# Performance work log

Hardware: AMD Instinct MI355X
Metric: run time of the kernel (lower is better)

Reference implementation:

```python
import math
import jax
import jax.numpy as jnp
from jax import lax

D_MODEL = 1024
BATCH = 4
SEQ = 8192
DEPTH = 4
DEC_BATCH = 16
DEC_SEQ = 16
PAST_LEN = 2048

CHUNK = 64
N_MIXERS = 2
N_GDN = (DEPTH + 1) // 2
N_DIFF = DEPTH // 2
RMS_EPS = 1e-6
F32 = jnp.float32

GDN_HEADS = 8
GDN_DK = 128
GDN_DV = 128
GDN_QK_WIDTH = GDN_HEADS * GDN_DK
GDN_WIDTH = GDN_HEADS * GDN_DV
CONV_WIDTH = 4
GDN_CONV_CH = 2 * GDN_QK_WIDTH + GDN_WIDTH
GDN_IN = GDN_CONV_CH + GDN_WIDTH + 2 * GDN_HEADS

DIFF_HEADS = 8
DIFF_QK_DIM = 64
DIFF_V_DIM = 2 * DIFF_QK_DIM
DIFF_QK_WIDTH = DIFF_HEADS * 2 * DIFF_QK_DIM
DIFF_WIDTH = DIFF_HEADS * DIFF_V_DIM
DIFF_IN = 2 * DIFF_QK_WIDTH + 2 * DIFF_WIDTH
Q_BLOCK = 128
ROPE_THETA = 10000.0


def rmsnorm(x, w):
    xf = x.astype(F32)
    y = xf * lax.rsqrt(jnp.mean(xf * xf, axis=-1, keepdims=True) + RMS_EPS)
    return (y * w.astype(F32)).astype(x.dtype)


def l2norm(x):
    return x * lax.rsqrt(jnp.sum(x * x, axis=-1, keepdims=True) + 1e-6)


def rope(x, pos):
    half = x.shape[-1] // 2
    inv = 1.0 / (ROPE_THETA ** (jnp.arange(half, dtype=F32) / half))
    ang = pos.astype(F32)[:, None] * inv[None, :]
    cos = jnp.cos(ang)[None, :, None, :]
    sin = jnp.sin(ang)[None, :, None, :]
    xf = x.astype(F32)
    x1, x2 = xf[..., :half], xf[..., half:]
    return jnp.concatenate([x1 * cos - x2 * sin, x2 * cos + x1 * sin], axis=-1).astype(x.dtype)


def causal_conv(u, buf, w):
    T = u.shape[1]
    full = jnp.concatenate([buf, u], axis=1)
    y = full[:, 0:T] * w[0]
    for j in range(1, CONV_WIDTH):
        y = y + full[:, j:j + T] * w[j]
    return jax.nn.silu(y), full[:, -(CONV_WIDTH - 1):]


def gdn_chunked(q, k, v, g, beta, s0, chunk):
    B, T, H, _ = q.shape
    dv = v.shape[-1]
    n = T // chunk

    def blocks(a):
        return jnp.swapaxes(a.reshape((B, n, chunk, H) + a.shape[3:]), 2, 3)

    q, k, v, g, beta = blocks(q), blocks(k), blocks(v), blocks(g), blocks(beta)
    G = jnp.cumsum(g, axis=-1)
    idx = jnp.arange(chunk)
    incl = idx[:, None] >= idx[None, :]
    strict = idx[:, None] > idx[None, :]
    decay = jnp.exp(jnp.where(incl, G[..., :, None] - G[..., None, :], -jnp.inf))
    kb = k * beta[..., None]
    A = jnp.where(strict, jnp.einsum("bnhid,bnhjd->bnhij", kb, k) * decay, 0.0)
    eye = jnp.eye(chunk, dtype=q.dtype)
    rhs = jnp.concatenate([v * beta[..., None], kb * jnp.exp(G)[..., None]], axis=-1)
    sol = lax.linalg.triangular_solve(eye + A, rhs, left_side=True, lower=True, unit_diagonal=True)
    u_intra, w = sol[..., :dv], sol[..., dv:]
    qk = jnp.einsum("bnhid,bnhjd->bnhij", q, k) * decay
    qg = q * jnp.exp(G)[..., None]
    kd = k * jnp.exp(G[..., -1:] - G)[..., None]
    g_last = jnp.exp(G[..., -1])

    def step(s, xs):
        u_i, w_i, qk_i, qg_i, kd_i, gl_i = xs
        u = u_i - jnp.einsum("bhcd,bhde->bhce", w_i, s)
        o = jnp.einsum("bhcd,bhde->bhce", qg_i, s) + jnp.einsum("bhij,bhje->bhie", qk_i, u)
        s = s * gl_i[..., None, None] + jnp.einsum("bhcd,bhce->bhde", kd_i, u)
        return s, o

    xs = (jnp.moveaxis(u_intra, 1, 0), jnp.moveaxis(w, 1, 0), jnp.moveaxis(qk, 1, 0),
          jnp.moveaxis(qg, 1, 0), jnp.moveaxis(kd, 1, 0), jnp.moveaxis(g_last, 1, 0))
    s_final, o = lax.scan(step, s0, xs)
    o = jnp.swapaxes(jnp.moveaxis(o, 0, 1), 2, 3).reshape(B, T, H, dv)
    return o, s_final


def gdn_mixer(h, conv_buf, s0, w_in, conv_w, a_log, dt_bias, o_norm, w_out):
    B, T, _ = h.shape
    proj = h @ w_in
    i1 = GDN_CONV_CH
    i2 = i1 + GDN_WIDTH
    i3 = i2 + GDN_HEADS
    qkv, z, a, b = proj[..., :i1], proj[..., i1:i2], proj[..., i2:i3], proj[..., i3:]
    qkv_c, new_buf = causal_conv(qkv, conv_buf, conv_w)
    qkv_c = qkv_c.astype(F32)
    q = l2norm(qkv_c[..., :GDN_QK_WIDTH].reshape(B, T, GDN_HEADS, GDN_DK)) * (GDN_DK ** -0.5)
    k = l2norm(qkv_c[..., GDN_QK_WIDTH:2 * GDN_QK_WIDTH].reshape(B, T, GDN_HEADS, GDN_DK))
    v = qkv_c[..., 2 * GDN_QK_WIDTH:].reshape(B, T, GDN_HEADS, GDN_DV)
    g = -jnp.exp(a_log.astype(F32)) * jax.nn.softplus(a.astype(F32) + dt_bias.astype(F32))
    beta = jax.nn.sigmoid(b.astype(F32))
    o, s_new = gdn_chunked(q, k, v, g, beta, s0.astype(F32), min(CHUNK, T))
    o = rmsnorm(o, o_norm) * jax.nn.silu(z.astype(F32).reshape(B, T, GDN_HEADS, GDN_DV))
    y = o.reshape(B, T, GDN_WIDTH).astype(h.dtype) @ w_out
    return y, new_buf, s_new.astype(s0.dtype)


def diff_project(h, w_in, pos):
    B, T, _ = h.shape
    proj = h @ w_in
    i1 = DIFF_QK_WIDTH
    i2 = 2 * DIFF_QK_WIDTH
    i3 = i2 + DIFF_WIDTH
    q = rope(proj[..., :i1].reshape(B, T, 2 * DIFF_HEADS, DIFF_QK_DIM), pos)
    k = rope(proj[..., i1:i2].reshape(B, T, 2 * DIFF_HEADS, DIFF_QK_DIM), pos)
    q = q.reshape(B, T, DIFF_HEADS, 2, DIFF_QK_DIM)
    k = k.reshape(B, T, DIFF_HEADS, 2, DIFF_QK_DIM)
    v = proj[..., i2:i3].reshape(B, T, DIFF_HEADS, DIFF_V_DIM)
    z = proj[..., i3:]
    return q, k, v, z


def diff_lambda(lq1, lk1, lq2, lk2, lam_init):
    return (jnp.exp(jnp.sum(lq1.astype(F32) * lk1.astype(F32)))
            - jnp.exp(jnp.sum(lq2.astype(F32) * lk2.astype(F32))) + lam_init)


def diff_attend(q, k, v, lam, mask):
    s = jnp.einsum("bqhcd,bkhcd->bhcqk", q.astype(F32) * (DIFF_QK_DIM ** -0.5), k.astype(F32))
    if mask is not None:
        s = jnp.where(mask, s, -jnp.inf)
    p = jax.nn.softmax(s, axis=-1)
    a = p[:, :, 0] - lam * p[:, :, 1]
    return jnp.einsum("bhqk,bkhe->bqhe", a, v.astype(F32))


def diff_attend_prompt(q, k, v, lam):
    B, T = q.shape[:2]
    nb = T // Q_BLOCK
    qb = jnp.swapaxes(q.reshape(B, nb, Q_BLOCK, DIFF_HEADS, 2, DIFF_QK_DIM), 0, 1)
    key_chunk = jnp.arange(T) // CHUNK

    def block(args):
        q_blk, bi = args
        q_chunk = (bi * Q_BLOCK + jnp.arange(Q_BLOCK)) // CHUNK
        mask = key_chunk[None, :] <= q_chunk[:, None]
        return diff_attend(q_blk, k, v, lam, mask)

    o = lax.map(block, (qb, jnp.arange(nb)))
    return jnp.swapaxes(o, 0, 1).reshape(B, T, DIFF_HEADS, DIFF_V_DIM)


def diff_output(o, z, subln, lam_init, w_out, dtype):
    B, T = o.shape[:2]
    o = rmsnorm(o, subln) * (1.0 - lam_init)
    o = o.reshape(B, T, DIFF_WIDTH) * jax.nn.silu(z.astype(F32))
    return o.astype(dtype) @ w_out


def trunk(x, c, pos, conv_bufs, gdn_states, past_k, past_v, p):
    B, T, _ = x.shape
    c_act = jax.nn.silu(c.astype(F32))
    states, convs, ks, vs = [], [], [], []
    for i in range(DEPTH):
        j = i // N_MIXERS
        ada = c_act @ p["w_ada"][i].astype(F32) + p["b_ada"][i].astype(F32)
        shift, scale, gate = jnp.split(ada[:, None, :], 3, axis=-1)
        h = (rmsnorm(x, p["norm_pre"][i]).astype(F32) * (1.0 + scale) + shift).astype(x.dtype)
        if i % N_MIXERS == 0:
            out, buf, st = gdn_mixer(h, conv_bufs[j], gdn_states[j], p["w_in_gdn"][j], p["conv_gdn"][j],
                                     p["a_log_gdn"][j], p["dt_bias_gdn"][j], p["onorm_gdn"][j],
                                     p["w_out_gdn"][j])
            convs.append(buf)
            states.append(st)
        else:
            lam_init = 0.8 - 0.6 * math.exp(-0.3 * i)
            lam = diff_lambda(p["lam_q1"][j], p["lam_k1"][j], p["lam_q2"][j], p["lam_k2"][j], lam_init)
            q, k, v, z = diff_project(h, p["w_in_diff"][j], pos)
            if past_k is None:
                o = diff_attend_prompt(q, k, v, lam)
            else:
                k_all = jnp.concatenate([past_k[j].reshape(B, -1, DIFF_HEADS, 2, DIFF_QK_DIM), k], axis=1)
                v_all = jnp.concatenate([past_v[j], v], axis=1)
                o = diff_attend(q, k_all, v_all, lam, None)
            out = diff_output(o, z, p["subln_diff"][j], lam_init, p["w_out_diff"][j], x.dtype)
            ks.append(k.reshape(B, T, DIFF_HEADS, 2 * DIFF_QK_DIM))
            vs.append(v)
        x = x + (gate * rmsnorm(out, p["norm_post"][i]).astype(F32)).astype(x.dtype)
    return x, jnp.stack(states), jnp.stack(convs), jnp.stack(ks), jnp.stack(vs)


def setup_inputs(seed: int = 0) -> dict:
    key = jax.random.key(seed)
    ks = iter(jax.random.split(key, 32))

    def nrm(shape, s=1.0):
        return jax.random.normal(next(ks), shape, F32) * s

    def unif(shape, lo, hi):
        return jax.random.uniform(next(ks), shape, F32, lo, hi)

    dt = jnp.exp(unif((N_GDN, GDN_HEADS), math.log(1e-3), math.log(1e-1)))
    return {
        "x_prompt": nrm((BATCH, SEQ, D_MODEL)),
        "x_sample": nrm((DEC_BATCH, DEC_SEQ, D_MODEL)),
        "c_prompt": nrm((BATCH, D_MODEL)),
        "c_sample": nrm((DEC_BATCH, D_MODEL)),
        "state_gdn": nrm((N_GDN, DEC_BATCH, GDN_HEADS, GDN_DK, GDN_DV), 0.1),
        "cache_conv": nrm((N_GDN, DEC_BATCH, CONV_WIDTH - 1, GDN_CONV_CH)),
        "cache_k": nrm((N_DIFF, DEC_BATCH, PAST_LEN, DIFF_HEADS, 2 * DIFF_QK_DIM)),
        "cache_v": nrm((N_DIFF, DEC_BATCH, PAST_LEN, DIFF_HEADS, DIFF_V_DIM)),
        "norm_pre": 1.0 + nrm((DEPTH, D_MODEL), 0.02),
        "norm_post": 1.0 + nrm((DEPTH, D_MODEL), 0.02),
        "w_ada": nrm((DEPTH, D_MODEL, 3 * D_MODEL), 0.5 * D_MODEL ** -0.5),
        "b_ada": nrm((DEPTH, 3 * D_MODEL), 0.02),
        "w_in_gdn": nrm((N_GDN, D_MODEL, GDN_IN), D_MODEL ** -0.5),
        "conv_gdn": nrm((N_GDN, CONV_WIDTH, GDN_CONV_CH), CONV_WIDTH ** -0.5),
        "a_log_gdn": jnp.log(unif((N_GDN, GDN_HEADS), 1.0, 16.0)),
        "dt_bias_gdn": dt + jnp.log(-jnp.expm1(-dt)),
        "onorm_gdn": 1.0 + nrm((N_GDN, GDN_DV), 0.02),
        "w_out_gdn": nrm((N_GDN, GDN_WIDTH, D_MODEL), GDN_WIDTH ** -0.5),
        "w_in_diff": nrm((N_DIFF, D_MODEL, DIFF_IN), D_MODEL ** -0.5),
        "lam_q1": nrm((N_DIFF, DIFF_QK_DIM), 0.1),
        "lam_k1": nrm((N_DIFF, DIFF_QK_DIM), 0.1),
        "lam_q2": nrm((N_DIFF, DIFF_QK_DIM), 0.1),
        "lam_k2": nrm((N_DIFF, DIFF_QK_DIM), 0.1),
        "subln_diff": 1.0 + nrm((N_DIFF, DIFF_V_DIM), 0.02),
        "w_out_diff": nrm((N_DIFF, DIFF_WIDTH, D_MODEL), DIFF_WIDTH ** -0.5),
    }


# ... rest of the reference not shown
```

## Files before the change

kernel.hip:

```cpp
#include <hip/hip_runtime.h>
#include <hip/hip_cooperative_groups.h>
#include <cstdio>
namespace cg = cooperative_groups;

#define DI __device__ __forceinline__
#define LAS __attribute__((address_space(3)))
typedef unsigned short bf16_t;
typedef short bf16x8 __attribute__((ext_vector_type(8)));
typedef short s16x4 __attribute__((ext_vector_type(4)));
typedef float f32x2 __attribute__((ext_vector_type(2)));
typedef float f32x4 __attribute__((ext_vector_type(4)));
typedef float f32x16 __attribute__((ext_vector_type(16)));
typedef unsigned u32x2 __attribute__((ext_vector_type(2)));
typedef unsigned u32x4 __attribute__((ext_vector_type(4)));
typedef __bf16 bf16x2_t __attribute__((ext_vector_type(2)));

#define REP_G1 1
#define REP_SCAN 1
#define REP_ATTN 1
#define REP_GIN 1
#define REP_GOUT 1
#define REP_PREP 1
DI int opaque_i(int v) { asm volatile("" : "+s"(v)); return v; }
constexpr int D = 1024, TP = 8192, BP = 4, BS = 16, TS = 16, PAST = 2048;
// ... 9 lines not shown
constexpr size_t OFF_STP = (size_t)M * D;
constexpr size_t OFF_CVP = OFF_STP + 2ull * 4 * 8 * 128 * 128;
constexpr size_t OFF_KP = OFF_CVP + 2ull * 4 * 3 * 3072;
constexpr size_t OFF_VP = OFF_KP + 2ull * MP * 1024;
constexpr size_t OFF_STS = OFF_VP + 2ull * MP * 1024;
constexpr size_t OFF_CVS = OFF_STS + 2ull * 16 * 8 * 128 * 128;
constexpr size_t OFF_KSO = OFF_CVS + 2ull * 16 * 3 * 3072;
constexpr size_t OFF_VSO = OFF_KSO + 2ull * MS * 1024;

constexpr size_t WS_WING = 0;
constexpr size_t WS_WOUTG = WS_WING + 2ull * 4096 * 1024 * 2;
constexpr size_t WS_WIND = WS_WOUTG + 2ull * 1024 * 1024 * 2;
constexpr size_t WS_WOUTD = WS_WIND + 2ull * 4096 * 1024 * 2;
constexpr size_t WS_ADA = WS_WOUTD + 2ull * 1024 * 1024 * 2;
constexpr size_t WS_ROPE = WS_ADA + 4ull * NB * 3072 * 4;
constexpr size_t WS_AB = WS_ROPE + 8208ull * 64 * 4;
constexpr size_t WS_GL = WS_AB + (size_t)M * 16 * 4;
constexpr size_t WS_HBUF = WS_GL + 32768;
constexpr size_t WS_ORAW = WS_HBUF + (size_t)M * 1024 * 2;
constexpr size_t WS_PROJ = WS_ORAW + 256;
constexpr size_t WS_R1 = WS_PROJ + (size_t)M * 4096 * 2;
constexpr size_t WS_KS = WS_R1;
constexpr size_t WS_VS = WS_KS + 16ull * KSROWS * 1024 * 2;
constexpr size_t WS_END = WS_R1 + (size_t)NITEM * ITEM_BYTES;

constexpr int LDS_BYTES = 131072;

struct Params { const float* in[25]; float* out; unsigned char* ws; };

DI float bf2f(bf16_t v) { return __uint_as_float(((unsigned)v) << 16); }
DI unsigned pk2(float a, float b) { f32x2 v = {a, b}; bf16x2_t r = __builtin_convertvector(v, bf16x2_t); return __builtin_bit_cast(unsigned, r); }
DI bf16_t f2bf(float a) { return (bf16_t)(pk2(a, 0.f) & 0xffffu); }
template <int CTRL> DI float dppf(float v) { return __builtin_bit_cast(float, __builtin_amdgcn_update_dpp(0, __builtin_bit_cast(int, v), CTRL, 0xf, 0xf, true)); }
DI float row_sum16(float v) { v += dppf<0x128>(v); v += dppf<0x124>(v); v += dppf<0x122>(v); v += dppf<0x121>(v); return v; }
DI float wave_sum(float v) { v = row_sum16(v); v += __shfl_xor(v, 16); v += __shfl_xor(v, 32); return v; }
DI float readlane_f(float v, int l) { return __builtin_bit_cast(float, __builtin_amdgcn_readlane(__builtin_bit_cast(int, v), l)); }
DI float siluf(float x) { return x / (1.f + __expf(-x)); }
DI int ppos(int idx) { const int d5 = idx & 31; return (idx & ~31) | (((d5 >> 2) & 3) << 3) | ((d5 >> 4) << 2) | (d5 & 3); }
DI int perm64(int ls) { return (ls & 15) | (((ls >> 4) & 1) << 5) | (((ls >> 5) & 1) << 4); }
DI void unpack8(const u32x4 v, float (&o)[8]) {
#pragma unroll
    for (int i = 0; i < 4; ++i) { o[2 * i] = __uint_as_float(v[i] << 16); o[2 * i + 1] = __uint_as_float(v[i] & 0xffff0000u); }
}
DI void g2l16(const void* gptr, unsigned lds_addr) {
    asm volatile("s_mov_b32 m0, %1\n\ts_nop 0\n\tglobal_load_lds_dwordx4 %0, off" :: "v"(gptr), "s"(lds_addr) : "memory", "m0");
}
// ... 121 lines not shown
        for (int ai = 0; ai < 2; ++ai)
#pragma unroll
            for (int m = 0; m < 4; ++m) {
                const int r = row0 + ai * 128 + m * 16;
                bf16_t* rowp = proj + (size_t)r * NPROJ + col0;
                bool tail; float* cp;
                if (r < MP) { const int t = r & (TP - 1), b = r >> 13; tail = t >= TP - 3; cp = conv_p + (size_t)(b * 3 + (t - (TP - 3))) * 3072; }
                else { const int rs = r - MP, t = rs & 15, b = rs >> 4; tail = t >= TS - 3; cp = conv_s + (size_t)(b * 3 + (t - (TS - 3))) * 3072; }
#pragma unroll
                for (int bj = 0; bj < 2; ++bj)
#pragma unroll
                    for (int n = 0; n < 2; ++n) {
                        const f32x4 v = acc[ai][bj][m][n];
                        u32x2 w; w.x = pk2(v[0], v[1]); w.y = pk2(v[2], v[3]);
                        *(u32x2*)(rowp + bj * 128 + n * 16) = w;
                        const int c = col0 + bj * 128 + n * 16;
                        if (tail && c < 3072) *(f32x4*)(cp + c) = v;
                    }
            }
    }
};

struct EpiDiffIn {
    bf16_t* proj; float* k_p; float* v_p; float* k_s; float* v_s; bf16_t* ks; bf16_t* vs; const float* rope;
    DI void operator()(const f32x4 (&acc)[2][2][4][2], const pg8::Unit& u, int wr, int wc, int fr, int fq) const {
        const int part = u.pn >> 2;
        const int row0 = u.pm * 256 + wr * 64 + fr;
        const int d0 = 16 * (wc & 1) + 4 * fq;
        const int cbase = u.pn * 256 + 64 * (wc >> 1) + d0;
#pragma unroll
        for (int ai = 0; ai < 2; ++ai)
#pragma unroll
            for (int m = 0; m < 4; ++m) {
                const int r = row0 + ai * 128 + m * 16;
                const int rs = r - MP;
                const int pidx = (r < MP) ? (r & (TP - 1)) : (TP + (rs & 15));
                f32x4 cs = {1.f, 1.f, 1.f, 1.f}, sn = {0.f, 0.f, 0.f, 0.f};
                if (part < 2) { cs = *(const f32x4*)(rope + (size_t)pidx * 64 + d0); sn = *(const f32x4*)(rope + (size_t)pidx * 64 + 32 + d0); }
#pragma unroll
                for (int bj = 0; bj < 2; ++bj) {
                    const f32x4 x1 = acc[ai][bj][m][0], x2 = acc[ai][bj][m][1];
                    f32x4 y1 = x1 * cs - x2 * sn, y2 = x2 * cs + x1 * sn;
                    const int col = cbase + bj * 128;
                    bf16_t* pp = proj + (size_t)r * NPROJ + col;
                    if (part == 0) { y1 *= QSCALE; y2 *= QSCALE; }
                    u32x2 w1, w2; w1.x = pk2(y1[0], y1[1]); w1.y = pk2(y1[2], y1[3]); w2.x = pk2(y2[0], y2[1]); w2.y = pk2(y2[2], y2[3]);
                    *(u32x2*)pp = w1; *(u32x2*)(pp + 32) = w2;
                    if (part == 1 || part == 2) {
                        const int cc = col - part * 1024;
                        float* op; bf16_t* sp = nullptr;
                        if (r < MP) op = (part == 1 ? k_p : v_p) + (size_t)r * 1024 + cc;
                        else { op = (part == 1 ? k_s : v_s) + (size_t)rs * 1024 + cc;
                               sp = (part == 1 ? ks : vs) + ((size_t)(rs >> 4) * KSROWS + PAST + (rs & 15)) * 1024 + cc; }
                        *(f32x4*)op = y1; *(f32x4*)(op + 32) = y2;
                        if (sp) { *(u32x2*)sp = w1; *(u32x2*)(sp + 32) = w2; }
                    }
                }
            }
    }
};

struct EpiOut {
    float* C;
    DI void operator()(const f32x4 (&acc)[2][2][4][2], const pg8::Unit& u, int wr, int wc, int fr, int fq) const {
        const int row0 = u.pm * 256 + wr * 64 + fr, col0 = u.pn * 256 + wc * 32 + 4 * fq;
#pragma unroll
        for (int ai = 0; ai < 2; ++ai)
#pragma unroll
            for (int m = 0; m < 4; ++m) {
                float* rowp = C + (size_t)(row0 + ai * 128 + m * 16) * 1024 + col0;
#pragma unroll
                for (int bj = 0; bj < 2; ++bj)
#pragma unroll
                    for (int n = 0; n < 2; ++n) *(f32x4*)(rowp + bj * 128 + n * 16) = acc[ai][bj][m][n];
            }
    }
};

// ... 145 lines not shown
            if (gdn) {
                float mine = 0.f;
#pragma unroll
                for (int c = 0; c < 16; ++c) {
                    float a = 0.f;
#pragma unroll
                    for (int q = 0; q < 4; ++q) { const f32x4 w4 = *(const LAS f32x4*)(wab + c * 1024 + 4 * (lane + 64 * q)); a += hv[q][0] * w4[0] + hv[q][1] * w4[1] + hv[q][2] * w4[2] + hv[q][3] * w4[3]; }
                    a = row_sum16(a);
                    if ((lane & 15) == c) mine = a;
                }
                mine += __shfl_xor(mine, 16); mine += __shfl_xor(mine, 32);
                if (lane < 16) AB[(size_t)r * 16 + lane] = mine;
            }
        }
    }
    if (layer < 4 && (layer & 1)) {
        const float* ck = P.in[6] + (size_t)j * 16 * PAST * 1024;
        const float* cv = P.in[7] + (size_t)j * 16 * PAST * 1024;
        bf16_t* KS = (bf16_t*)(ws + WS_KS); bf16_t* VS = (bf16_t*)(ws + WS_VS);
        const size_t nun = (size_t)16 * PAST * 128;
        for (size_t u = (size_t)blockIdx.x * 512 + tid; u < 2 * nun; u += (size_t)G * 512) {
            const bool isv = u >= nun; const size_t uu = isv ? u - nun : u;
            const size_t b = uu / ((size_t)PAST * 128), rem = uu % ((size_t)PAST * 128);
            const float* sp = (isv ? cv : ck) + uu * 8;
            const f32x4 a = *(const f32x4*)sp, c = *(const f32x4*)(sp + 4);
            u32x4 w; w.x = pk2(a[0], a[1]); w.y = pk2(a[2], a[3]); w.z = pk2(c[0], c[1]); w.w = pk2(c[2], c[3]);
            *(u32x4*)((isv ? VS : KS) + b * KSROWS * 1024 + rem * 8) = w;
        }
        const size_t npad = (size_t)16 * 48 * 128;
        for (size_t u = (size_t)blockIdx.x * 512 + tid; u < 2 * npad; u += (size_t)G * 512) {
            const bool isv = u >= npad; const size_t uu = isv ? u - npad : u;
            const size_t b = uu / (48 * 128), rem = uu % (48 * 128);
            *(u32x4*)((isv ? VS : KS) + (b * KSROWS + PAST + TS) * 1024 + rem * 8) = (u32x4){0u, 0u, 0u, 0u};
        }
    }
}

DI void phase_g1(const Params& P, LAS unsigned char* lds, int layer) {
    int tid_ = threadIdx.x; asm volatile("" : "+v"(tid_)); const int tid = tid_, wid = __builtin_amdgcn_readfirstlane(tid >> 6), lane = tid & 63, G = gridDim.x;
    const int fr = lane & 15, fq = lane >> 4;
    unsigned char* ws = P.ws;
    const int j = layer >> 1;
    const bf16_t* proj = (const bf16_t*)(ws + WS_PROJ);
    const float* AB = (const float*)(ws + WS_AB);
    float* GL = (float*)(ws + WS_GL);
    const float* convw = P.in[13] + (size_t)j * 4 * 3072;
    const float* cconv = P.in[5] + (size_t)j * 16 * 3 * 3072;
    LAS unsigned char* Qs = lds;
    LAS unsigned char* Ks = lds + 17408;
    LAS unsigned char* VBt = lds + 34816;
    LAS unsigned char* KBt = lds + 53248;
    LAS float* A32 = (LAS float*)(lds + 71680);
    LAS unsigned char* Ts = lds + 88320;
    LAS unsigned char* QKs = lds + 97536;
    LAS float* Gs = (LAS float*)(lds + 105728);

// ... 41 lines not shown
                        in8[0] = a[0]; in8[1] = a[1]; in8[2] = a[2]; in8[3] = a[3]; in8[4] = bb[0]; in8[5] = bb[1]; in8[6] = bb[2]; in8[7] = bb[3];
                    }
                }
#pragma unroll
                for (int e = 0; e < 8; ++e) { win[0][e] = win[1][e]; win[1][e] = win[2][e]; win[2][e] = win[3][e]; win[3][e] = in8[e]; }
                if (k >= 3) {
                    const bool rv = (lr < nvalid);
                    float ss = 0.f;
#pragma unroll
                    for (int e = 0; e < 8; ++e) {
                        const float y = win[0][e] * wv[0][e] + win[1][e] * wv[1][e] + win[2][e] * wv[2][e] + win[3][e] * wv[3][e];
                        const float s = rv ? siluf(y) : 0.f;
                        val[k - 3][e] = s; ss += s * s;
                    }
                    ss = row_sum16(ss);
                    rn[k - 3] = rsqrtf(ss + 1e-6f);
                }
            }
        } else if (wid == 7) {
            const int r = row0 + (lane < nvalid ? lane : 0);
            const bool valid = lane < nvalid;
            const float a = AB[(size_t)r * 16 + h], bb = AB[(size_t)r * 16 + 8 + h];
            const float xa = a + P.in[15][j * 8 + h];
            const float sp = xa > 20.f ? xa : log1pf(__expf(xa));
            float g = valid ? -__expf(P.in[14][j * 8 + h]) * sp : 0.f;
            const float beta = valid ? 1.f / (1.f + __expf(-bb)) : 0.f;
#pragma unroll
            for (int o = 1; o < 64; o <<= 1) { const float t = __shfl_up(g, o); if (lane >= o) g += t; }
            const float glast = readlane_f(g, 63);
            Gs[lane] = g; Gs[64 + lane] = beta; Gs[128 + lane] = __expf(g); Gs[192 + lane] = __expf(glast - g);
            if (lane == 0) GL[item] = __expf(glast);
        }
        __syncthreads();
        if (tid < 384) {
#pragma unroll
            for (int rr = 0; rr < 8; ++rr) {
                const int row = 8 * rb + rr;
                const float beta = Gs[64 + row], eG = Gs[128 + row];
                if (part == 0) {
                    const float sc = rn[rr] * 0.08838834764831845f;
                    float q[8];
#pragma unroll
                    for (int e = 0; e < 8; ++e) q[e] = val[rr][e] * sc;
                    u32x4 w; w.x = pk2(q[0], q[1]); w.y = pk2(q[2], q[3]); w.z = pk2(q[4], q[5]); w.w = pk2(q[6], q[7]);
                    *(LAS u32x4*)(Qs + row * 272 + l16 * 16) = w;
                    bf16_t* qg = (bf16_t*)(ib + 49152) + row * 128;
                    u32x2 g0, g1; g0.x = pk2(q[0] * eG, q[1] * eG); g0.y = pk2(q[2] * eG, q[3] * eG); g1.x = pk2(q[4] * eG, q[5] * eG); g1.y = pk2(q[6] * eG, q[7] * eG);
// ... 257 lines not shown
#pragma unroll
                    for (int i = 0; i < 4; ++i) {
                        const int lr = 16 * mt + 4 * fq + i;
                        const float ov = o[mt][i] * r4[i] * onw * siluf(bf2f(zr[mt][i]));
                        const bf16_t ob = f2bf(ov);
                        if (lr < nvalid) obb[(unsigned)((16 * mt + i) * 1024) + oo] = ob;
                    }
                }
            }
        }
        {
            int lz = lane; asm volatile("" : "+v"(lz));
            const unsigned so = (unsigned)(4 * (lz >> 4) * 128 + 16 * wid + (lz & 15));
#pragma unroll
            for (int mt = 0; mt < 8; ++mt)
#pragma unroll
                for (int i = 0; i < 4; ++i) stout[(unsigned)((16 * mt + i) * 128) + so] = st[mt][i];
        }
#undef SCAN_G2L
#undef SCAN_LOADU
    }
}

DI void phase_attn(const Params& P, LAS unsigned char* lds, int layer) {
    int tid_ = threadIdx.x; asm volatile("" : "+v"(tid_)); const int tid = tid_, wid = __builtin_amdgcn_readfirstlane(tid >> 6), lane = tid & 63, G = gridDim.x;
    unsigned char* ws = P.ws;
    const int j = layer >> 1;
    const int comp = wid >> 2, rg = wid & 3, r32 = lane & 31, h2 = lane >> 5;
    const int q4 = (lane & 15) >> 2, p4 = lane & 3, blk = (lane >> 4) & 1;
    const bf16_t* proj = (const bf16_t*)(ws + WS_PROJ);
    bf16_t* OB = (bf16_t*)(ws + WS_HBUF);
    const float lam_init = 0.8f - 0.6f * expf(-0.3f * (float)layer);
    float lam;
    {
        float d1 = 0.f, d2 = 0.f;
        for (int i = 0; i < 64; ++i) { d1 += P.in[19][j * 64 + i] * P.in[20][j * 64 + i]; d2 += P.in[21][j * 64 + i] * P.in[22][j * 64 + i]; }
        lam = expf(d1) - expf(d2) + lam_init;
    }
    const float* subln = P.in[23] + j * 128;
    constexpr int TB = 35840;
    const int vb = (G % 8 == 0) ? (blockIdx.x % 8) * (G / 8) + blockIdx.x / 8 : blockIdx.x;
    const int nrounds = (G == 256) ? 9 : (2176 + G - 1) / G;
    for (int k = 0; k < nrounds; ++k) {
        int id;
        if (G == 256) {
            if (k < 8) { const int seq = vb >> 3, sub = vb & 7; const int qt = (k & 1) ? (16 * (k >> 1) + 15 - sub) : (16 * (k >> 1) + sub); id = seq * 64 + qt; }
            else { if (vb >= 128) break; id = 2048 + vb; }
        } else { id = vb + k * G; if (id >= 2176) break; }
        int h, qrow0, nt_all, nt_mine, last_valid, kvstride; const bf16_t* Kp; const bf16_t* Vp; bool sample;
        if (id < 2048) {
            const int seq = id >> 6, qt = id & 63, b = seq >> 3; h = seq & 7; sample = false;
            qrow0 = b * TP + 128 * qt + 32 * rg; nt_all = 2 * qt + 2; nt_mine = (rg < 2) ? 2 * qt + 1 : 2 * qt + 2; last_valid = 64; kvstride = NPROJ;
            Kp = proj + (size_t)(b * TP) * NPROJ + 1024 + h * 128; Vp = proj + (size_t)(b * TP) * NPROJ + 2048 + h * 128;
        } else {
            const int s = id - 2048, b = s >> 3; h = s & 7; sample = true;
            qrow0 = MP + b * TS; nt_all = 33; nt_mine = (rg == 0) ? 33 : 0; last_valid = 16; kvstride = 1024;
            Kp = (const bf16_t*)(ws + WS_KS) + (size_t)b * KSROWS * 1024 + h * 128; Vp = (const bf16_t*)(ws + WS_VS) + (size_t)b * KSROWS * 1024 + h * 128;
        }
        bf16x8 qf[4];
        {
            const int qr = qrow0 + (sample ? (r32 & 15) : r32);
            const bf16_t* qp = proj + (size_t)qr * NPROJ + h * 128 + comp * 64 + 8 * h2;
#pragma unroll
            for (int s = 0; s < 4; ++s) qf[s] = *(const bf16x8*)(qp + 16 * s);
        }
        f32x16 O[4];
#pragma unroll
        for (int et = 0; et < 4; ++et)
#pragma unroll
            for (int i = 0; i < 16; ++i) O[et][i] = 0.f;
        float m = -INFINITY, l = 0.f;
        u32x4 pk[2], pv[2];
#define ATT_LOAD(kt) do { _Pragma("unroll") for (int _p = 0; _p < 2; ++_p) { const int _cid = tid + 512 * _p, _row = _cid >> 4, _ch = _cid & 15; \
            pk[_p] = *(const u32x4*)(Kp + (size_t)(64 * (kt) + _row) * kvstride + _ch * 8); pv[_p] = *(const u32x4*)(Vp + (size_t)(64 * (kt) + _row) * kvstride + _ch * 8); } } while (0)
#define ATT_STORE(bufi) do { LAS unsigned char* _bb = lds + (bufi) * TB; _Pragma("unroll") for (int _p = 0; _p < 2; ++_p) { const int _cid = tid + 512 * _p, _row = _cid >> 4, _ch = _cid & 15; \
            *(LAS u32x4*)(_bb + _row * 272 + _ch * 16) = pk[_p]; *(LAS u32x4*)(_bb + 17408 + _row * 288 + _ch * 16) = pv[_p]; } } while (0)
        ATT_LOAD(0);
        ATT_STORE(0);
        __syncthreads();
        for (int kt = 0; kt < nt_all; ++kt) {
            if (kt + 1 < nt_all) ATT_LOAD(kt + 1);
            if (kt < nt_mine) {
                LAS unsigned char* Kb = lds + (kt & 1) * TB; LAS unsigned char* Vb = Kb + 17408;
                f32x16 s0, s1;
#pragma unroll
                for (int i = 0; i < 16; ++i) { s0[i] = 0.f; s1[i] = 0.f; }
#pragma unroll
                for (int s = 0; s < 4; ++s) {
                    const bf16x8 k0 = *(const LAS bf16x8*)(Kb + r32 * 272 + (comp * 64 + 16 * s + 8 * h2) * 2);
                    const bf16x8 k1 = *(const LAS bf16x8*)(Kb + (32 + r32) * 272 + (comp * 64 + 16 * s + 8 * h2) * 2);
                    s0 = MFMA32(k0, qf[s], s0); s1 = MFMA32(k1, qf[s], s1);
                }
                if (kt == nt_all - 1 && last_valid < 64) {
#pragma unroll
                    for (int i = 0; i < 16; ++i) {
                        const int key = (i & 3) + 8 * (i >> 2) + 4 * h2;
                        if (key >= last_valid) s0[i] = -INFINITY;
                        if (32 + key >= last_valid) s1[i] = -INFINITY;
                    }
                }
                float mx = s0[0];
#pragma unroll
                for (int i = 1; i < 16; ++i) mx = fmaxf(mx, s0[i]);
#pragma unroll
                for (int i = 0; i < 16; ++i) mx = fmaxf(mx, s1[i]);
                mx = fmaxf(mx, __shfl_xor(mx, 32));
                const float mn = fmaxf(m, mx);
                if (__any(mn > m)) {
                    const float alpha = __builtin_amdgcn_exp2f(m - mn);
                    l *= alpha;
#pragma unroll
                    for (int et = 0; et < 4; ++et)
#pragma unroll
                        for (int i = 0; i < 16; ++i) O[et][i] *= alpha;
                    m = mn;
                }
                float ps = 0.f;
#pragma unroll
                for (int i = 0; i < 16; ++i) { s0[i] = __builtin_amdgcn_exp2f(s0[i] - m); s1[i] = __builtin_amdgcn_exp2f(s1[i] - m); ps += s0[i] + s1[i]; }
                l += ps;
                bf16x8 pf[2][2];
                {
                    u32x4 w;
                    w.x = pk2(s0[0], s0[1]); w.y = pk2(s0[2], s0[3]); w.z = pk2(s0[4], s0[5]); w.w = pk2(s0[6], s0[7]); pf[0][0] = __builtin_bit_cast(bf16x8, w);
                    w.x = pk2(s0[8], s0[9]); w.y = pk2(s0[10], s0[11]); w.z = pk2(s0[12], s0[13]); w.w = pk2(s0[14], s0[15]); pf[0][1] = __builtin_bit_cast(bf16x8, w);
                    w.x = pk2(s1[0], s1[1]); w.y = pk2(s1[2], s1[3]); w.z = pk2(s1[4], s1[5]); w.w = pk2(s1[6], s1[7]); pf[1][0] = __builtin_bit_cast(bf16x8, w);
                    w.x = pk2(s1[8], s1[9]); w.y = pk2(s1[10], s1[11]); w.z = pk2(s1[12], s1[13]); w.w = pk2(s1[14], s1[15]); pf[1][1] = __builtin_bit_cast(bf16x8, w);
                }
#pragma unroll
                for (int kt2 = 0; kt2 < 2; ++kt2)
#pragma unroll
                    for (int s2 = 0; s2 < 2; ++s2) {
                        const int keyrow = 32 * kt2 + 16 * s2 + 4 * h2 + q4;
#pragma unroll
                        for (int et = 0; et < 4; ++et) {
                            const s16x4 lo = __builtin_amdgcn_ds_read_tr16_b64_v4i16((LAS s16x4*)(Vb + keyrow * 288 + (32 * et + 16 * blk) * 2 + 8 * p4));
                            const s16x4 hi = __builtin_amdgcn_ds_read_tr16_b64_v4i16((LAS s16x4*)(Vb + (keyrow + 8) * 288 + (32 * et + 16 * blk) * 2 + 8 * p4));
                            const bf16x8 vf = __builtin_shufflevector(lo, hi, 0, 1, 2, 3, 4, 5, 6, 7);
                            O[et] = MFMA32(vf, pf[kt2][s2], O[et]);
                        }
                    }
            }
            if (kt + 1 < nt_all) ATT_STORE((kt + 1) & 1);
            __syncthreads();
        }
#undef ATT_LOAD
#undef ATT_STORE
        const float lt = l + __shfl_xor(l, 32);
        const float inv = (nt_mine > 0) ? 1.f / lt : 0.f;
        LAS float* XO = (LAS float*)lds;
        if (comp == 1) {
            const float sc = inv * lam;
#pragma unroll
            for (int et = 0; et < 4; ++et)
#pragma unroll
                for (int i = 0; i < 16; ++i) XO[(rg * 128 + 32 * et + (i & 3) + 8 * (i >> 2) + 4 * h2) * 32 + r32] = O[et][i] * sc;
        }
        __syncthreads();
        if (comp == 0 && nt_mine > 0) {
            float ss = 0.f;
#pragma unroll
            for (int et = 0; et < 4; ++et)
#pragma unroll
                for (int i = 0; i < 16; ++i) { const float v = O[et][i] * inv - XO[(rg * 128 + 32 * et + (i & 3) + 8 * (i >> 2) + 4 * h2) * 32 + r32]; O[et][i] = v; ss += v * v; }
            ss += __shfl_xor(ss, 32);
            const float rstd = rsqrtf(ss * (1.f / 128.f) + RMS_EPS) * (1.f - lam_init);
            const bool rvalid = sample ? (r32 < TS) : true;
            const int row = qrow0 + r32;
            if (rvalid) {
#pragma unroll
// ... 23 lines not shown
    LAS unsigned char* lds = (LAS unsigned char*)lds_raw;
    cg::grid_group grid = cg::this_grid();
    const CParP KP = (CParP)__builtin_amdgcn_kernarg_segment_ptr();
    for (int rep = opaque_i(REP_PREP); rep > 0; --rep) { LOADP(); phase_prep(P, lds); }
    grid.sync();
    for (int layer = 0; layer < 4; ++layer) {
        const int j = layer >> 1;
        { LOADP(); phase_elem(P, lds, layer); }
        grid.sync();
        for (int rep = opaque_i(REP_GIN); rep > 0; --rep) {
            LOADP();
            pg8::StaticOrder S; S.init(M, NPROJ, gridDim.x, blockIdx.x);
            pg8::Gemm g;
            g.A = (const bf16_t*)(ws + WS_HBUF); g.M = M; g.N = NPROJ; g.K = 1024;
            if (!(layer & 1)) {
                g.Bt = (const bf16_t*)(ws + WS_WING) + (size_t)j * 4096 * 1024;
                EpiGdnIn E; E.proj = (bf16_t*)(ws + WS_PROJ); E.conv_p = P.out + OFF_CVP + (size_t)j * 4 * 3 * 3072; E.conv_s = P.out + OFF_CVS + (size_t)j * 16 * 3 * 3072;
                pg8::gemm_phase(lds, g, S, E);
            } else {
                g.Bt = (const bf16_t*)(ws + WS_WIND) + (size_t)j * 4096 * 1024;
                EpiDiffIn E; E.proj = (bf16_t*)(ws + WS_PROJ);
                E.k_p = P.out + OFF_KP + (size_t)j * MP * 1024; E.v_p = P.out + OFF_VP + (size_t)j * MP * 1024;
                E.k_s = P.out + OFF_KSO + (size_t)j * MS * 1024; E.v_s = P.out + OFF_VSO + (size_t)j * MS * 1024;
                E.ks = (bf16_t*)(ws + WS_KS); E.vs = (bf16_t*)(ws + WS_VS); E.rope = (const float*)(ws + WS_ROPE);
                pg8::gemm_phase(lds, g, S, E);
            }
        }
        grid.sync();
        if (!(layer & 1)) {
            for (int rep = opaque_i(REP_G1); rep > 0; --rep) { LOADP(); phase_g1(P, lds, layer); }
            grid.sync();
            for (int rep = opaque_i(REP_SCAN); rep > 0; --rep) { LOADP(); phase_scan(P, lds, layer); }
        } else {
            for (int rep = opaque_i(REP_ATTN); rep > 0; --rep) { LOADP(); phase_attn(P, lds, layer); }
        }
        grid.sync();
        for (int rep = opaque_i(REP_GOUT); rep > 0; --rep) {
            LOADP();
            pg8::StaticOrder S; S.init(M, 1024, gridDim.x, blockIdx.x);
            pg8::Gemm g;
            g.A = (const bf16_t*)(ws + WS_HBUF); g.M = M; g.N = 1024; g.K = 1024;
            g.Bt = (const bf16_t*)(ws + ((layer & 1) ? WS_WOUTD : WS_WOUTG)) + (size_t)j * 1024 * 1024;
            EpiOut E; E.C = (float*)(ws + WS_PROJ);
            pg8::gemm_phase(lds, g, S, E);
        }
        grid.sync();
    }
// ... 24 lines not shown
```

Baseline: 7.342 ms.

## Pipeline diff-attention with head-major K/V copies and direct global-to-LDS loads

The diff-attention input epilogue now also writes head-major bf16 K/V copies for prompt rows, and the sample KV cache layout becomes head-major too, so each attention tile reads contiguous 128-wide rows. The attention loop is restructured into a 4-buffer software pipeline: direct global-to-LDS loads with swizzled layout, QK^T for the next tile overlapped with PV for the previous tile, and scheduling hints that interleave MFMA and VALU work. It also remaps work items across XCDs and rewrites softplus without log1pf. The cost is extra workspace and extra global writes for the K/V copies, plus more complex masking and edge handling.

```diff
diff --git a/kernel.hip b/kernel.hip
--- a/kernel.hip
+++ b/kernel.hip
@@ -55,6 +55,8 @@
 constexpr size_t WS_R1 = WS_PROJ + (size_t)M * 4096 * 2;
 constexpr size_t WS_KS = WS_R1;
 constexpr size_t WS_VS = WS_KS + 16ull * KSROWS * 1024 * 2;
+constexpr size_t WS_KH = WS_VS + 16ull * KSROWS * 1024 * 2;
+constexpr size_t WS_VH = WS_KH + (size_t)MP * 1024 * 2;
 constexpr size_t WS_END = WS_R1 + (size_t)NITEM * ITEM_BYTES;
 
 constexpr int LDS_BYTES = 131072;
@@ -222,7 +224,7 @@
 };
 
 struct EpiDiffIn {
-    bf16_t* proj; float* k_p; float* v_p; float* k_s; float* v_s; bf16_t* ks; bf16_t* vs; const float* rope;
+    bf16_t* proj; float* k_p; float* v_p; float* k_s; float* v_s; bf16_t* ks; bf16_t* vs; bf16_t* kh; bf16_t* vh; const float* rope;
     DI void operator()(const f32x4 (&acc)[2][2][4][2], const pg8::Unit& u, int wr, int wc, int fr, int fq) const {
         const int part = u.pn >> 2;
         const int row0 = u.pm * 256 + wr * 64 + fr;
@@ -248,12 +250,14 @@
                     *(u32x2*)pp = w1; *(u32x2*)(pp + 32) = w2;
                     if (part == 1 || part == 2) {
                         const int cc = col - part * 1024;
-                        float* op; bf16_t* sp = nullptr;
-                        if (r < MP) op = (part == 1 ? k_p : v_p) + (size_t)r * 1024 + cc;
+                        const int hh = cc >> 7, dd = cc & 127;
+                        float* op; bf16_t* sp;
+                        if (r < MP) { op = (part == 1 ? k_p : v_p) + (size_t)r * 1024 + cc;
+                               sp = (part == 1 ? kh : vh) + ((size_t)((r >> 13) * 8 + hh) * TP + (r & (TP - 1))) * 128 + dd; }
                         else { op = (part == 1 ? k_s : v_s) + (size_t)rs * 1024 + cc;
-                               sp = (part == 1 ? ks : vs) + ((size_t)(rs >> 4) * KSROWS + PAST + (rs & 15)) * 1024 + cc; }
+                               sp = (part == 1 ? ks : vs) + ((size_t)((rs >> 4) * 8 + hh) * KSROWS + PAST + (rs & 15)) * 128 + dd; }
                         *(f32x4*)op = y1; *(f32x4*)(op + 32) = y2;
-                        if (sp) { *(u32x2*)sp = w1; *(u32x2*)(sp + 32) = w2; }
+                        *(u32x2*)sp = w1; *(u32x2*)(sp + 32) = w2;
                     }
                 }
             }
@@ -445,16 +449,17 @@
         for (size_t u = (size_t)blockIdx.x * 512 + tid; u < 2 * nun; u += (size_t)G * 512) {
             const bool isv = u >= nun; const size_t uu = isv ? u - nun : u;
             const size_t b = uu / ((size_t)PAST * 128), rem = uu % ((size_t)PAST * 128);
+            const size_t row = rem >> 7, c8 = rem & 127, hh = c8 >> 4, d8 = c8 & 15;
             const float* sp = (isv ? cv : ck) + uu * 8;
             const f32x4 a = *(const f32x4*)sp, c = *(const f32x4*)(sp + 4);
             u32x4 w; w.x = pk2(a[0], a[1]); w.y = pk2(a[2], a[3]); w.z = pk2(c[0], c[1]); w.w = pk2(c[2], c[3]);
-            *(u32x4*)((isv ? VS : KS) + b * KSROWS * 1024 + rem * 8) = w;
-        }
-        const size_t npad = (size_t)16 * 48 * 128;
+            *(u32x4*)((isv ? VS : KS) + ((b * 8 + hh) * KSROWS + row) * 128 + d8 * 8) = w;
+        }
+        const size_t npad = (size_t)128 * 48 * 16;
         for (size_t u = (size_t)blockIdx.x * 512 + tid; u < 2 * npad; u += (size_t)G * 512) {
             const bool isv = u >= npad; const size_t uu = isv ? u - npad : u;
-            const size_t b = uu / (48 * 128), rem = uu % (48 * 128);
-            *(u32x4*)((isv ? VS : KS) + (b * KSROWS + PAST + TS) * 1024 + rem * 8) = (u32x4){0u, 0u, 0u, 0u};
+            const size_t sq = uu / (48 * 16), rem = uu % (48 * 16);
+            *(u32x4*)((isv ? VS : KS) + (sq * KSROWS + PAST + TS) * 128 + rem * 8) = (u32x4){0u, 0u, 0u, 0u};
         }
     }
 }
@@ -542,7 +547,9 @@
             const bool valid = lane < nvalid;
             const float a = AB[(size_t)r * 16 + h], bb = AB[(size_t)r * 16 + 8 + h];
             const float xa = a + P.in[15][j * 8 + h];
-            const float sp = xa > 20.f ? xa : log1pf(__expf(xa));
+            const float ey = __expf(-fabsf(xa));
+            const float lp = (ey < 0.01f) ? ey * (1.f - ey * (0.5f - ey * 0.33333334f)) : __logf(1.f + ey);
+            const float sp = fmaxf(xa, 0.f) + lp;
             float g = valid ? -__expf(P.in[14][j * 8 + h]) * sp : 0.f;
             const float beta = valid ? 1.f / (1.f + __expf(-bb)) : 0.f;
 #pragma unroll
@@ -846,12 +853,64 @@
     }
 }
 
+DI void att_s(LAS unsigned char* Ka, int t, const bf16x8 (&qf)[4], f32x16& s0, f32x16& s1) {
+#pragma unroll
+    for (int i = 0; i < 16; ++i) { s0[i] = 0.f; s1[i] = 0.f; }
+    bf16x8 kf[8];
+#pragma unroll
+    for (int s = 0; s < 4; ++s) { kf[2 * s] = *(const LAS bf16x8*)(Ka + (t ^ (s << 5))); kf[2 * s + 1] = *(const LAS bf16x8*)(Ka + 8192 + (t ^ (s << 5))); }
+#pragma unroll
+    for (int s = 0; s < 4; ++s) { s0 = MFMA32(kf[2 * s], qf[s], s0); s1 = MFMA32(kf[2 * s + 1], qf[s], s1); }
+}
+template <bool MASK>
+DI float att_softmax(f32x16& s0, f32x16& s1, float& m, float& l, bf16x8 (&pf)[2][2], int h2, int nvk) {
+    if (MASK) {
+#pragma unroll
+        for (int i = 0; i < 16; ++i) {
+            const int key = (i & 3) + 8 * (i >> 2) + 4 * h2;
+            s0[i] = (key < nvk) ? s0[i] : -INFINITY;
+            s1[i] = (32 + key < nvk) ? s1[i] : -INFINITY;
+        }
+    }
+    float mx = s0[0];
+#pragma unroll
+    for (int i = 1; i < 16; ++i) mx = fmaxf(mx, s0[i]);
+#pragma unroll
+    for (int i = 0; i < 16; ++i) mx = fmaxf(mx, s1[i]);
+    mx = fmaxf(mx, __shfl_xor(mx, 32));
+    const float mn = fmaxf(m, mx);
+    const float alpha = __builtin_amdgcn_exp2f(m - mn);
+    m = mn;
+    float ps = 0.f;
+#pragma unroll
+    for (int i = 0; i < 16; ++i) { s0[i] = __builtin_amdgcn_exp2f(s0[i] - mn); s1[i] = __builtin_amdgcn_exp2f(s1[i] - mn); ps += s0[i] + s1[i]; }
+    l = l * alpha + ps;
+    u32x4 w;
+    w.x = pk2(s0[0], s0[1]); w.y = pk2(s0[2], s0[3]); w.z = pk2(s0[4], s0[5]); w.w = pk2(s0[6], s0[7]); pf[0][0] = __builtin_bit_cast(bf16x8, w);
+    w.x = pk2(s0[8], s0[9]); w.y = pk2(s0[10], s0[11]); w.z = pk2(s0[12], s0[13]); w.w = pk2(s0[14], s0[15]); pf[0][1] = __builtin_bit_cast(bf16x8, w);
+    w.x = pk2(s1[0], s1[1]); w.y = pk2(s1[2], s1[3]); w.z = pk2(s1[4], s1[5]); w.w = pk2(s1[6], s1[7]); pf[1][0] = __builtin_bit_cast(bf16x8, w);
+    w.x = pk2(s1[8], s1[9]); w.y = pk2(s1[10], s1[11]); w.z = pk2(s1[12], s1[13]); w.w = pk2(s1[14], s1[15]); pf[1][1] = __builtin_bit_cast(bf16x8, w);
+    return alpha;
+}
+DI void att_pv(LAS unsigned char* Va, int q4, f32x16 (&O)[4], const bf16x8 (&pf)[2][2]) {
+    s16x4 lo[16], hi[16];
+#define PV_LD(i) do { LAS unsigned char* _vp = Va + ((((i) >> 2) ^ q4) << 6) + (32 * (((i) >> 1) & 1) + 16 * ((i) & 1)) * 256; \
+        lo[i] = __builtin_amdgcn_ds_read_tr16_b64_v4i16((LAS s16x4*)_vp); hi[i] = __builtin_amdgcn_ds_read_tr16_b64_v4i16((LAS s16x4*)(_vp + 8 * 256)); } while (0)
+    PV_LD(0); PV_LD(1); PV_LD(2);
+#pragma unroll
+    for (int i = 0; i < 16; ++i) {
+        if (i + 3 < 16) PV_LD(i + 3);
+        const bf16x8 vf = __builtin_shufflevector(lo[i], hi[i], 0, 1, 2, 3, 4, 5, 6, 7);
+        O[i >> 2] = MFMA32(vf, pf[(i >> 1) & 1][i & 1], O[i >> 2]);
+    }
+#undef PV_LD
+}
+
 DI void phase_attn(const Params& P, LAS unsigned char* lds, int layer) {
     int tid_ = threadIdx.x; asm volatile("" : "+v"(tid_)); const int tid = tid_, wid = __builtin_amdgcn_readfirstlane(tid >> 6), lane = tid & 63, G = gridDim.x;
     unsigned char* ws = P.ws;
     const int j = layer >> 1;
     const int comp = wid >> 2, rg = wid & 3, r32 = lane & 31, h2 = lane >> 5;
-    const int q4 = (lane & 15) >> 2, p4 = lane & 3, blk = (lane >> 4) & 1;
     const bf16_t* proj = (const bf16_t*)(ws + WS_PROJ);
     bf16_t* OB = (bf16_t*)(ws + WS_HBUF);
     const float lam_init = 0.8f - 0.6f * expf(-0.3f * (float)layer);
@@ -862,24 +921,26 @@
         lam = expf(d1) - expf(d2) + lam_init;
     }
     const float* subln = P.in[23] + j * 128;
-    constexpr int TB = 35840;
+    constexpr int TB = 32768;
     const int vb = (G % 8 == 0) ? (blockIdx.x % 8) * (G / 8) + blockIdx.x / 8 : blockIdx.x;
     const int nrounds = (G == 256) ? 9 : (2176 + G - 1) / G;
+#define ATT_WAITV(n) asm volatile("s_waitcnt vmcnt(" #n ")" ::: "memory")
+#define ATT_BAR() do { asm volatile("" ::: "memory"); __builtin_amdgcn_s_barrier(); asm volatile("" ::: "memory"); } while (0)
     for (int k = 0; k < nrounds; ++k) {
         int id;
         if (G == 256) {
-            if (k < 8) { const int seq = vb >> 3, sub = vb & 7; const int qt = (k & 1) ? (16 * (k >> 1) + 15 - sub) : (16 * (k >> 1) + sub); id = seq * 64 + qt; }
+            if (k < 8) { const int xcd = vb >> 5, idx = vb & 31; const int seq = xcd * 4 + (k >> 1); const int qt = (k & 1) ? idx : (63 - idx); id = seq * 64 + qt; }
             else { if (vb >= 128) break; id = 2048 + vb; }
         } else { id = vb + k * G; if (id >= 2176) break; }
-        int h, qrow0, nt_all, nt_mine, last_valid, kvstride; const bf16_t* Kp; const bf16_t* Vp; bool sample;
+        int h, qrow0, nt_all, nt_mine, last_valid; const int kvstride = 128; const bf16_t* Kp; const bf16_t* Vp; bool sample;
         if (id < 2048) {
             const int seq = id >> 6, qt = id & 63, b = seq >> 3; h = seq & 7; sample = false;
-            qrow0 = b * TP + 128 * qt + 32 * rg; nt_all = 2 * qt + 2; nt_mine = (rg < 2) ? 2 * qt + 1 : 2 * qt + 2; last_valid = 64; kvstride = NPROJ;
-            Kp = proj + (size_t)(b * TP) * NPROJ + 1024 + h * 128; Vp = proj + (size_t)(b * TP) * NPROJ + 2048 + h * 128;
+            qrow0 = b * TP + 128 * qt + 32 * rg; nt_all = 2 * qt + 2; nt_mine = (rg < 2) ? 2 * qt + 1 : 2 * qt + 2; last_valid = 64 * nt_mine;
+            Kp = (const bf16_t*)(ws + WS_KH) + (size_t)seq * TP * 128; Vp = (const bf16_t*)(ws + WS_VH) + (size_t)seq * TP * 128;
         } else {
             const int s = id - 2048, b = s >> 3; h = s & 7; sample = true;
-            qrow0 = MP + b * TS; nt_all = 33; nt_mine = (rg == 0) ? 33 : 0; last_valid = 16; kvstride = 1024;
-            Kp = (const bf16_t*)(ws + WS_KS) + (size_t)b * KSROWS * 1024 + h * 128; Vp = (const bf16_t*)(ws + WS_VS) + (size_t)b * KSROWS * 1024 + h * 128;
+            qrow0 = MP + b * TS; nt_all = 34; nt_mine = (rg == 0) ? 34 : 0; last_valid = PAST + TS;
+            Kp = (const bf16_t*)(ws + WS_KS) + (size_t)s * KSROWS * 128; Vp = (const bf16_t*)(ws + WS_VS) + (size_t)s * KSROWS * 128;
         }
         bf16x8 qf[4];
         {
@@ -894,82 +955,70 @@
 #pragma unroll
             for (int i = 0; i < 16; ++i) O[et][i] = 0.f;
         float m = -INFINITY, l = 0.f;
-        u32x4 pk[2], pv[2];
-#define ATT_LOAD(kt) do { _Pragma("unroll") for (int _p = 0; _p < 2; ++_p) { const int _cid = tid + 512 * _p, _row = _cid >> 4, _ch = _cid & 15; \
-            pk[_p] = *(const u32x4*)(Kp + (size_t)(64 * (kt) + _row) * kvstride + _ch * 8); pv[_p] = *(const u32x4*)(Vp + (size_t)(64 * (kt) + _row) * kvstride + _ch * 8); } } while (0)
-#define ATT_STORE(bufi) do { LAS unsigned char* _bb = lds + (bufi) * TB; _Pragma("unroll") for (int _p = 0; _p < 2; ++_p) { const int _cid = tid + 512 * _p, _row = _cid >> 4, _ch = _cid & 15; \
-            *(LAS u32x4*)(_bb + _row * 272 + _ch * 16) = pk[_p]; *(LAS u32x4*)(_bb + 17408 + _row * 288 + _ch * 16) = pv[_p]; } } while (0)
-        ATT_LOAD(0);
-        ATT_STORE(0);
-        __syncthreads();
-        for (int kt = 0; kt < nt_all; ++kt) {
-            if (kt + 1 < nt_all) ATT_LOAD(kt + 1);
-            if (kt < nt_mine) {
-                LAS unsigned char* Kb = lds + (kt & 1) * TB; LAS unsigned char* Vb = Kb + 17408;
-                f32x16 s0, s1;
-#pragma unroll
-                for (int i = 0; i < 16; ++i) { s0[i] = 0.f; s1[i] = 0.f; }
-#pragma unroll
-                for (int s = 0; s < 4; ++s) {
-                    const bf16x8 k0 = *(const LAS bf16x8*)(Kb + r32 * 272 + (comp * 64 + 16 * s + 8 * h2) * 2);
-                    const bf16x8 k1 = *(const LAS bf16x8*)(Kb + (32 + r32) * 272 + (comp * 64 + 16 * s + 8 * h2) * 2);
-                    s0 = MFMA32(k0, qf[s], s0); s1 = MFMA32(k1, qf[s], s1);
-                }
-                if (kt == nt_all - 1 && last_valid < 64) {
-#pragma unroll
-                    for (int i = 0; i < 16; ++i) {
-                        const int key = (i & 3) + 8 * (i >> 2) + 4 * h2;
-                        if (key >= last_valid) s0[i] = -INFINITY;
-                        if (32 + key >= last_valid) s1[i] = -INFINITY;
-                    }
-                }
-                float mx = s0[0];
-#pragma unroll
-                for (int i = 1; i < 16; ++i) mx = fmaxf(mx, s0[i]);
-#pragma unroll
-                for (int i = 0; i < 16; ++i) mx = fmaxf(mx, s1[i]);
-                mx = fmaxf(mx, __shfl_xor(mx, 32));
-                const float mn = fmaxf(m, mx);
-                if (__any(mn > m)) {
-                    const float alpha = __builtin_amdgcn_exp2f(m - mn);
-                    l *= alpha;
-#pragma unroll
-                    for (int et = 0; et < 4; ++et)
-#pragma unroll
-                        for (int i = 0; i < 16; ++i) O[et][i] *= alpha;
-                    m = mn;
-                }
-                float ps = 0.f;
-#pragma unroll
-                for (int i = 0; i < 16; ++i) { s0[i] = __builtin_amdgcn_exp2f(s0[i] - m); s1[i] = __builtin_amdgcn_exp2f(s1[i] - m); ps += s0[i] + s1[i]; }
-                l += ps;
-                bf16x8 pf[2][2];
-                {
-                    u32x4 w;
-                    w.x = pk2(s0[0], s0[1]); w.y = pk2(s0[2], s0[3]); w.z = pk2(s0[4], s0[5]); w.w = pk2(s0[6], s0[7]); pf[0][0] = __builtin_bit_cast(bf16x8, w);
-                    w.x = pk2(s0[8], s0[9]); w.y = pk2(s0[10], s0[11]); w.z = pk2(s0[12], s0[13]); w.w = pk2(s0[14], s0[15]); pf[0][1] = __builtin_bit_cast(bf16x8, w);
-                    w.x = pk2(s1[0], s1[1]); w.y = pk2(s1[2], s1[3]); w.z = pk2(s1[4], s1[5]); w.w = pk2(s1[6], s1[7]); pf[1][0] = __builtin_bit_cast(bf16x8, w);
-                    w.x = pk2(s1[8], s1[9]); w.y = pk2(s1[10], s1[11]); w.z = pk2(s1[12], s1[13]); w.w = pk2(s1[14], s1[15]); pf[1][1] = __builtin_bit_cast(bf16x8, w);
-                }
-#pragma unroll
-                for (int kt2 = 0; kt2 < 2; ++kt2)
-#pragma unroll
-                    for (int s2 = 0; s2 < 2; ++s2) {
-                        const int keyrow = 32 * kt2 + 16 * s2 + 4 * h2 + q4;
-#pragma unroll
-                        for (int et = 0; et < 4; ++et) {
-                            const s16x4 lo = __builtin_amdgcn_ds_read_tr16_b64_v4i16((LAS s16x4*)(Vb + keyrow * 288 + (32 * et + 16 * blk) * 2 + 8 * p4));
-                            const s16x4 hi = __builtin_amdgcn_ds_read_tr16_b64_v4i16((LAS s16x4*)(Vb + (keyrow + 8) * 288 + (32 * et + 16 * blk) * 2 + 8 * p4));
-                            const bf16x8 vf = __builtin_shufflevector(lo, hi, 0, 1, 2, 3, 4, 5, 6, 7);
-                            O[et] = MFMA32(vf, pf[kt2][s2], O[et]);
-                        }
-                    }
-            }
-            if (kt + 1 < nt_all) ATT_STORE((kt + 1) & 1);
-            __syncthreads();
-        }
-#undef ATT_LOAD
-#undef ATT_STORE
+        bf16x8 pf[2][2];
+#pragma unroll
+        for (int a = 0; a < 2; ++a)
+#pragma unroll
+            for (int c2 = 0; c2 < 2; ++c2) pf[a][c2] = (bf16x8){0, 0, 0, 0, 0, 0, 0, 0};
+        f32x16 sA0, sA1, sB0, sB1;
+        const bf16_t* gsrc;
+        {
+            const int rowl = lane >> 4, c = lane & 15;
+            const int row0 = 16 * (wid & 3) + rowl;
+            const int lc = (wid < 4) ? (c ^ (row0 & 15)) : (c ^ ((row0 & 3) << 2));
+            gsrc = ((wid < 4) ? Kp : Vp) + (size_t)row0 * kvstride + lc * 8;
+        }
+#define ATT_G2L(kt, bufi) do { _Pragma("unroll") for (int _i = 0; _i < 4; ++_i) { \
+            const bf16_t* _s = gsrc + (size_t)(64 * (kt) + 4 * _i) * kvstride; \
+            if (wid < 4) _s += (((lane & 15) ^ ((16 * (wid & 3) + 4 * _i + (lane >> 4)) & 15)) - ((lane & 15) ^ ((16 * (wid & 3) + (lane >> 4)) & 15))) * 8; \
+            g2l16(_s, lds_u32(lds + (bufi) * TB + (4 * wid + _i) * 1024)); } } while (0)
+        asm volatile("" :: "v"(qf[0]), "v"(qf[1]), "v"(qf[2]), "v"(qf[3]));
+        __syncthreads();
+        ATT_G2L(0, 0);
+        if (nt_all > 1) { ATT_G2L(1, 1); ATT_WAITV(4); } else { ATT_WAITV(0); }
+        ATT_BAR();
+        {
+            const int koff = r32 * 256, t = ((comp * 8 + h2) ^ (r32 & 15)) << 4;
+            att_s(lds + koff, t, qf, sA0, sA1);
+        }
+#define ATT_ITER(KT, sC0, sC1, sN0, sN1, EDGE) do { \
+            const int kt = (KT); \
+            int lo_ = lane; asm volatile("" : "+v"(lo_)); \
+            const int r32_ = lo_ & 31, h2_ = lo_ >> 5, q4_ = (lo_ & 15) >> 2, p4_ = lo_ & 3, blk_ = (lo_ >> 4) & 1; \
+            const int koff_ = r32_ * 256, t_ = ((comp * 8 + h2_) ^ (r32_ & 15)) << 4; \
+            const int voff_ = (4 * h2_ + q4_) * 256 + (2 * blk_ + (p4_ >> 1)) * 16 + (p4_ & 1) * 8; \
+            ATT_WAITV(0); ATT_BAR(); \
+            if (kt + 2 < nt_all) ATT_G2L(kt + 2, (kt + 2) & 3); \
+            att_s(lds + ((kt + 1) & 3) * TB + koff_, t_, qf, sN0, sN1); \
+            if (!(EDGE) || kt >= 1) att_pv(lds + ((kt - 1) & 3) * TB + 16384 + voff_, q4_, O, pf); \
+            const float alpha = att_softmax<EDGE>(sC0, sC1, m, l, pf, h2_, last_valid - 64 * kt); \
+            asm volatile("" :: "v"(l), "v"(pf[0][0]), "v"(pf[0][1]), "v"(pf[1][0]), "v"(pf[1][1]));     \
+            _Pragma("unroll") for (int _g = 0; _g < 24; ++_g) { __builtin_amdgcn_sched_group_barrier(0x008, 1, 0); __builtin_amdgcn_sched_group_barrier(0x002, 7, 0); } \
+            if (__any(alpha != 1.f)) { \
+                _Pragma("unroll") for (int et = 0; et < 4; ++et) _Pragma("unroll") for (int i = 0; i < 16; ++i) O[et][i] *= alpha; } \
+            } while (0)
+        {
+            const int npairs = nt_all >> 1;
+            ATT_ITER(0, sA0, sA1, sB0, sB1, true);
+            ATT_ITER(1, sB0, sB1, sA0, sA1, true);
+            for (int pp = 1; pp < npairs - 1; ++pp) {
+                ATT_ITER(2 * pp, sA0, sA1, sB0, sB1, false);
+                ATT_ITER(2 * pp + 1, sB0, sB1, sA0, sA1, false);
+            }
+            if (npairs > 1) {
+                ATT_ITER(nt_all - 2, sA0, sA1, sB0, sB1, true);
+                ATT_ITER(nt_all - 1, sB0, sB1, sA0, sA1, true);
+            }
+        }
+        {
+            const int lt = nt_all - 1;
+            const int h2b = lane >> 5, q4 = (lane & 15) >> 2, p4 = lane & 3, blk = (lane >> 4) & 1;
+            const int voff = (4 * h2b + q4) * 256 + (2 * blk + (p4 >> 1)) * 16 + (p4 & 1) * 8;
+            att_pv(lds + (lt & 3) * TB + 16384 + voff, q4, O, pf);
+        }
+        __syncthreads();
+#undef ATT_ITER
+#undef ATT_G2L
         const float lt = l + __shfl_xor(l, 32);
         const float inv = (nt_mine > 0) ? 1.f / lt : 0.f;
         LAS float* XO = (LAS float*)lds;
@@ -1039,7 +1088,7 @@
                 EpiDiffIn E; E.proj = (bf16_t*)(ws + WS_PROJ);
                 E.k_p = P.out + OFF_KP + (size_t)j * MP * 1024; E.v_p = P.out + OFF_VP + (size_t)j * MP * 1024;
                 E.k_s = P.out + OFF_KSO + (size_t)j * MS * 1024; E.v_s = P.out + OFF_VSO + (size_t)j * MS * 1024;
-                E.ks = (bf16_t*)(ws + WS_KS); E.vs = (bf16_t*)(ws + WS_VS); E.rope = (const float*)(ws + WS_ROPE);
+                E.ks = (bf16_t*)(ws + WS_KS); E.vs = (bf16_t*)(ws + WS_VS); E.kh = (bf16_t*)(ws + WS_KH); E.vh = (bf16_t*)(ws + WS_VH); E.rope = (const float*)(ws + WS_ROPE);
                 pg8::gemm_phase(lds, g, S, E);
             }
         }
```

Result: no change. 7.243 ms (-1.4%).
